# Optimization experiments

Measured on AMD Instinct MI355X. Metric: run time of the kernel, lower is better.

Reference implementation:

```python
"""One hybrid decoder layer: parallel Mamba-2 SSD and stick-breaking attention branches merged by per-channel sigmoid gates (Griffin-style), followed by a causal ConvFFN.

Inputs : x (BATCH, SEQ, D_MODEL) float32 plus per-layer parameters stacked on a leading DEPTH axis.
Output : (BATCH, SEQ, D_MODEL).

Layer:
  u   = RMSNorm(x)
  P   = u @ w_in  -> [z | x_ssm, B, C | dt | q | k | v | gate logits]
  y1  = W_ssm_out( GroupRMSNorm( SSD(conv(x_ssm,B,C), dt) * silu(z) ) )
  y2  = W_att_out( StickBreaking(QKnorm(q), QKnorm(k), v) )
  x   = x + W_o( sigmoid(g1) * y1 + sigmoid(g2) * y2 )
  x   = x + W_down( silu(dwconv3(u2 W_a)) * (u2 W_b) ),  u2 = RMSNorm(x)
"""
import math
import jax, jax.numpy as jnp
from jax import lax
import numpy as np

D_MODEL = 2048
BATCH = 2
SEQ = 4096
DEPTH = 1

SSM_EXPAND = 2
D_INNER = SSM_EXPAND * D_MODEL
SSM_HEAD_DIM = 64
SSM_HEADS = D_INNER // SSM_HEAD_DIM
SSM_GROUPS = 8
SSM_HEADS_PER_GROUP = SSM_HEADS // SSM_GROUPS
SSM_STATE = 128
SSM_CONV = 4
SSM_CONV_DIM = D_INNER + 2 * SSM_GROUPS * SSM_STATE
CHUNK = 128
SB_HEADS = 16
SB_HEAD_DIM = 128
SB_WIDTH = SB_HEADS * SB_HEAD_DIM
Q_BLOCK = 128
N_BRANCHES = 2
FFN_DIM = 5632
FFN_CONV = 3
EPS = 1e-6

_SPLIT_SIZES = [D_INNER, SSM_CONV_DIM, SSM_HEADS, SB_WIDTH, SB_WIDTH, SB_WIDTH, N_BRANCHES * D_MODEL]
D_IN_PROJ = sum(_SPLIT_SIZES)
SPLIT_IDX = [int(v) for v in np.cumsum(_SPLIT_SIZES)[:-1]]


def rms_norm(x, w):
    xf = x.astype(jnp.float32)
    y = xf * lax.rsqrt(jnp.mean(xf * xf, axis=-1, keepdims=True) + EPS)
    return (y * w.astype(jnp.float32)).astype(x.dtype)


def causal_dwconv(x, w, b):
    K = w.shape[0]
    S = x.shape[1]
    xp = jnp.pad(x, ((0, 0), (K - 1, 0), (0, 0)))
    y = b
    for k in range(K):
        y = y + w[k] * xp[:, k:k + S, :]
    return y


def ssd_chunked(x, dt, a_neg, Bm, Cm):
    """Mamba-2 SSD, chunked form.
    x (b,l,h,p), dt (b,l,h), a_neg (h), Bm/Cm (b,l,g,n) -> y (b,l,h,p)."""
    b, l, h, p = x.shape
    G, E, N = SSM_GROUPS, SSM_HEADS_PER_GROUP, SSM_STATE
    nc = l // CHUNK
    dtype = x.dtype
    xc = x.reshape(b, nc, CHUNK, G, E, p)
    dtc = dt.reshape(b, nc, CHUNK, G, E)
    Bc = Bm.reshape(b, nc, CHUNK, G, N)
    Cc = Cm.reshape(b, nc, CHUNK, G, N)
    a = dtc.astype(jnp.float32) * a_neg.reshape(G, E).astype(jnp.float32)
    a = jnp.moveaxis(a, 2, -1)
    acs = jnp.cumsum(a, axis=-1)
    idx = jnp.arange(CHUNK)
    causal = idx[:, None] >= idx[None, :]
    seg = acs[..., :, None] - acs[..., None, :]
    Lmat = jnp.exp(jnp.where(causal, seg, -jnp.inf)).astype(dtype)
    xdt = xc * dtc[..., None]
    cb = jnp.einsum('bcqgn,bcsgn->bcgqs', Cc, Bc)
    y_diag = jnp.einsum('bcgqs,bcgeqs,bcsgep->bcqgep', cb, Lmat, xdt)
    decay_states = jnp.exp(acs[..., -1:] - acs).astype(dtype)
    states = jnp.einsum('bcsgn,bcges,bcsgep->bcgepn', Bc, decay_states, xdt)
    chunk_decay = jnp.exp(acs[..., -1]).astype(dtype)

    def step(hstate, inp):
        s_c, d_c = inp
        return hstate * d_c[..., None, None] + s_c, hstate

    h0 = jnp.zeros((b, G, E, p, N), dtype)
    _, prev = lax.scan(step, h0, (jnp.moveaxis(states, 1, 0), jnp.moveaxis(chunk_decay, 1, 0)))
    prev = jnp.moveaxis(prev, 0, 1)
    y_off = jnp.einsum('bcqgn,bcgepn,bcgeq->bcqgep', Cc, prev, jnp.exp(acs).astype(dtype))
    return (y_diag + y_off).reshape(b, l, h, p)


def stick_breaking_attention(q, k, v):
    """q,k,v (b,h,S,d). A[t,s] = sigmoid(z_ts) * prod_{s<j<t} (1 - sigmoid(z_tj)), s < t."""
    b, h, S, d = q.shape
    nb = S // Q_BLOCK
    scale = 1.0 / math.sqrt(d)
    key_pos = jnp.arange(S)

    def block(i):
        start = i * Q_BLOCK
        qb = lax.dynamic_slice_in_dim(q, start, Q_BLOCK, axis=2)
        z = jnp.einsum('bhqd,bhkd->bhqk', qb, k).astype(jnp.float32) * scale
        q_pos = start + jnp.arange(Q_BLOCK)
        mask = key_pos[None, :] < q_pos[:, None]
        log_beta = jax.nn.log_sigmoid(z)
        log_keep = jnp.where(mask, jax.nn.log_sigmoid(-z), 0.0)
        later = lax.cumsum(log_keep, axis=log_keep.ndim - 1, reverse=True) - log_keep
        att = jnp.where(mask, jnp.exp(log_beta + later), 0.0)
        return jnp.einsum('bhqk,bhkd->bhqd', att.astype(v.dtype), v)

    out = lax.map(block, jnp.arange(nb))
    return jnp.moveaxis(out, 0, 2).reshape(b, h, S, d)


def setup_inputs(seed: int = 0) -> dict:
    key = jax.random.key(seed)
    ks = jax.random.split(key, 24)
    f32 = jnp.float32
    L = DEPTH

    def nrm(k, shape, scale):
        return jax.random.normal(k, shape, f32) * scale

    x = jax.random.normal(ks[0], (BATCH, SEQ, D_MODEL), f32)
    norm1_w = 1.0 + nrm(ks[1], (L, D_MODEL), 0.01)
    w_in = nrm(ks[2], (L, D_MODEL, D_IN_PROJ), D_MODEL ** -0.5)
    conv_ssm_w = nrm(ks[3], (L, SSM_CONV, SSM_CONV_DIM), SSM_CONV ** -0.5)
    conv_ssm_b = nrm(ks[4], (L, SSM_CONV_DIM), 0.01)
    dt0 = jnp.exp(jax.random.uniform(ks[5], (L, SSM_HEADS), f32, math.log(1e-3), math.log(1e-1)))
    dt_bias = dt0 + jnp.log(-jnp.expm1(-dt0))
    a_log = jnp.log(jax.random.uniform(ks[6], (L, SSM_HEADS), f32, 1.0, 16.0))
    d_skip = 1.0 + nrm(ks[7], (L, SSM_HEADS), 0.01)
    ssm_norm_w = 1.0 + nrm(ks[8], (L, D_INNER), 0.01)
    q_norm_w = 1.0 + nrm(ks[9], (L, SB_HEAD_DIM), 0.01)
    k_norm_w = 1.0 + nrm(ks[10], (L, SB_HEAD_DIM), 0.01)
    gate_b = nrm(ks[11], (L, N_BRANCHES * D_MODEL), 0.01)
    w_ssm_out = nrm(ks[12], (L, D_INNER, D_MODEL), D_INNER ** -0.5)
    w_att_out = nrm(ks[13], (L, SB_WIDTH, D_MODEL), SB_WIDTH ** -0.5)
    w_o = nrm(ks[14], (L, D_MODEL, D_MODEL), D_MODEL ** -0.5)
    norm2_w = 1.0 + nrm(ks[15], (L, D_MODEL), 0.01)
    w_up = nrm(ks[16], (L, D_MODEL, 2 * FFN_DIM), D_MODEL ** -0.5)
    conv_ffn_w = nrm(ks[17], (L, FFN_CONV, FFN_DIM), FFN_CONV ** -0.5)
    conv_ffn_b = nrm(ks[18], (L, FFN_DIM), 0.01)
    w_down = nrm(ks[19], (L, FFN_DIM, D_MODEL), FFN_DIM ** -0.5)
    return {"x": x, "norm1_w": norm1_w, "w_in": w_in, "conv_ssm_w": conv_ssm_w,
            "conv_ssm_b": conv_ssm_b, "dt_bias": dt_bias, "a_log": a_log, "d_skip": d_skip,
            "ssm_norm_w": ssm_norm_w, "q_norm_w": q_norm_w, "k_norm_w": k_norm_w,
            "gate_b": gate_b, "w_ssm_out": w_ssm_out, "w_att_out": w_att_out, "w_o": w_o,
            "norm2_w": norm2_w, "w_up": w_up, "conv_ffn_w": conv_ffn_w,
            "conv_ffn_b": conv_ffn_b, "w_down": w_down}


def reference(x, norm1_w, w_in, conv_ssm_w, conv_ssm_b, dt_bias, a_log, d_skip,
              ssm_norm_w, q_norm_w, k_norm_w, gate_b, w_ssm_out, w_att_out, w_o,
              norm2_w, w_up, conv_ffn_w, conv_ffn_b, w_down):
    b, S, _ = x.shape
    for l in range(DEPTH):
        u = rms_norm(x, norm1_w[l])
        proj = u @ w_in[l]
        z, xbc, dt_raw, q, k, v, gate_logits = jnp.split(proj, SPLIT_IDX, axis=-1)

        xbc = jax.nn.silu(causal_dwconv(xbc, conv_ssm_w[l], conv_ssm_b[l]))
        xs, Bm, Cm = jnp.split(xbc, [D_INNER, D_INNER + SSM_GROUPS * SSM_STATE], axis=-1)
        dt = jax.nn.softplus(dt_raw + dt_bias[l])
        a_neg = -jnp.exp(a_log[l])
        xs_h = xs.reshape(b, S, SSM_HEADS, SSM_HEAD_DIM)
        y = ssd_chunked(xs_h, dt, a_neg,
                        Bm.reshape(b, S, SSM_GROUPS, SSM_STATE),
                        Cm.reshape(b, S, SSM_GROUPS, SSM_STATE))
        y = y + d_skip[l][:, None] * xs_h
        y = y.reshape(b, S, D_INNER) * jax.nn.silu(z)
        y = rms_norm(y.reshape(b, S, SSM_GROUPS, D_INNER // SSM_GROUPS),
                     ssm_norm_w[l].reshape(SSM_GROUPS, D_INNER // SSM_GROUPS)).reshape(b, S, D_INNER)
        y_ssm = y @ w_ssm_out[l]

        qh = rms_norm(q.reshape(b, S, SB_HEADS, SB_HEAD_DIM), q_norm_w[l]).transpose(0, 2, 1, 3)
        kh = rms_norm(k.reshape(b, S, SB_HEADS, SB_HEAD_DIM), k_norm_w[l]).transpose(0, 2, 1, 3)
        vh = v.reshape(b, S, SB_HEADS, SB_HEAD_DIM).transpose(0, 2, 1, 3)
        att = stick_breaking_attention(qh, kh, vh)
        y_att = att.transpose(0, 2, 1, 3).reshape(b, S, SB_WIDTH) @ w_att_out[l]

        gates = jax.nn.sigmoid(gate_logits + gate_b[l]).reshape(b, S, N_BRANCHES, D_MODEL)
        mixed = gates[:, :, 0, :] * y_ssm + gates[:, :, 1, :] * y_att
        x = x + mixed @ w_o[l]

        u2 = rms_norm(x, norm2_w[l])
        up = u2 @ w_up[l]
        a_in, g_in = jnp.split(up, [FFN_DIM], axis=-1)
        a_in = causal_dwconv(a_in, conv_ffn_w[l], conv_ffn_b[l])
        x = x + (jax.nn.silu(a_in) * g_in) @ w_down[l]
    return x
```

## Files before the change

### kernel.hip

```cpp
#include <hip/hip_runtime.h>
#include <hip/hip_cooperative_groups.h>
#include <cstdio>
#include <cstdint>
namespace cg = cooperative_groups;
#ifndef MK_N_LAUNCHES
#define MK_N_LAUNCHES 1
#endif
#include <hip/hip_runtime.h>
#include <cstdio>
#include <cstdint>
namespace pg8 {
#define PG8_LAS __attribute__((address_space(3)))
typedef unsigned short bf16_t;
typedef short bf16x8 __attribute__((ext_vector_type(8)));
typedef float f32x4 __attribute__((ext_vector_type(4)));
typedef unsigned u32x4 __attribute__((ext_vector_type(4)));
constexpr int BM = 256, BK = 64, HALF = 128, HTB = HALF * BK * 2  , STAGE_BYTES = 8 * HTB, NXCD = 8, WGM = 8;

__host__ __device__ __forceinline__ int lds_byte(int r, int c) { const int st = (r >> 4) * 2 + (c >> 5), rr = r & 15, cc = c & 31, ob = rr * 64 + cc * 2; return st * 1024 + (ob ^ (((ob >> 9) & 1) << 5)); }
__host__ __device__ __forceinline__ void stage_rc(int b, int& R, int& C) { const int st = b / 1024, sb = b % 1024, swz = sb ^ (((sb >> 9) & 1) << 5); R = (st >> 1) * 16 + swz / 64; C = (st & 1) * 32 + (swz % 64) / 2; }
__host__ __device__ __forceinline__ int perm32(int rho) { const int n = rho >> 4, i = rho & 15; return 8 * (i >> 2) + 4 * n + (i & 3); }

struct Unit { int pm, pn; };
struct Gemm { const bf16_t* A; const bf16_t* Bt; int M, N, K; };
// ... 31 lines not shown
                if (MODE == 4) rs = __builtin_amdgcn_rsqf(rowss[row] * (1.0f / 2048.0f) + 1e-6f);
#pragma unroll
                for (int bj = 0; bj < 2; ++bj) {
                    const int col = col0 + bj * HALF; const size_t off = (size_t)row * ldc + col;
                    f32x4 v0 = acc[ai][bj][m][0], v1 = acc[ai][bj][m][1];
                    if (MODE == 1 || MODE == 2) {
                        const u32x4 gw = *(const u32x4*)(G + (size_t)row * ldg + gcol0 + col);
                        const f32x4 b0 = *(const f32x4*)(gb + col), b1 = *(const f32x4*)(gb + col + 4);
                        f32x4 s0, s1;
                        s0[0] = sigmoidf_(bflo(gw[0]) + b0[0]); s0[1] = sigmoidf_(bfhi(gw[0]) + b0[1]); s0[2] = sigmoidf_(bflo(gw[1]) + b0[2]); s0[3] = sigmoidf_(bfhi(gw[1]) + b0[3]);
                        s1[0] = sigmoidf_(bflo(gw[2]) + b1[0]); s1[1] = sigmoidf_(bfhi(gw[2]) + b1[1]); s1[2] = sigmoidf_(bflo(gw[3]) + b1[2]); s1[3] = sigmoidf_(bfhi(gw[3]) + b1[3]);
                        v0 = v0 * s0; v1 = v1 * s1;
                        if (MODE == 1) { *(f32x4*)(T1 + off) = v0; *(f32x4*)(T1 + off + 4) = v1; }
                        else { v0 = v0 + *(const f32x4*)(T1 + off); v1 = v1 + *(const f32x4*)(T1 + off + 4); }
                    }
                    if (MODE == 3) {
                        v0 = v0 + *(const f32x4*)(X0 + off); v1 = v1 + *(const f32x4*)(X0 + off + 4);
                        *(f32x4*)(T1 + off) = v0; *(f32x4*)(T1 + off + 4) = v1;
                        ssq += (v0[0] * v0[0] + v0[1] * v0[1]) + (v0[2] * v0[2] + v0[3] * v0[3]) + (v1[0] * v1[0] + v1[1] * v1[1]) + (v1[2] * v1[2] + v1[3] * v1[3]);
                        v0 = v0 * *(const f32x4*)(gb + col); v1 = v1 * *(const f32x4*)(gb + col + 4);
                    }
                    if (MODE == 4) { v0 = v0 * rs; v1 = v1 * rs; }
                    if (MODE == 5) {
                        v0 = v0 + *(const f32x4*)(T1 + off); v1 = v1 + *(const f32x4*)(T1 + off + 4);
                        *(f32x4*)(T1 + off) = v0; *(f32x4*)(T1 + off + 4) = v1;
                    }
                    if (MODE == 0 || MODE == 2 || MODE == 3 || MODE == 4) {
                        u32x4 w; w.x = cvt_pk_bf16(v0[0], v0[1]); w.y = cvt_pk_bf16(v0[2], v0[3]); w.z = cvt_pk_bf16(v1[0], v1[1]); w.w = cvt_pk_bf16(v1[2], v1[3]);
                        *(u32x4*)(O + off) = w;
                    }
                }
                if (MODE == 3) { ssq += __shfl_xor(ssq, 16); ssq += __shfl_xor(ssq, 32); if (fq == 0) atomicAdd(rowss + row, ssq); }
            }
    }
};

template <class Epi, class Sched, bool ALIGN_EPI = false, bool SP2 = false>
__device__ __forceinline__ void gemm_phase(PG8_LAS unsigned char* lds, const Gemm g, const Sched& S, const Epi& E) {
    const int tid = threadIdx.x, wid = __builtin_amdgcn_readfirstlane(tid >> 6), lane = tid & 63, wr = wid >> 2, wc = wid & 3, fr = lane & 15, fq = lane >> 4;
    const int K = g.K, nt = K / BK;
    unsigned voffA[2], voffB[2];
#pragma unroll
    for (int i = 0; i < 2; ++i) { int R, C; stage_rc(tid * 16 + i * 8192, R, C); const int Rb = Epi::PERM ? ((R & ~31) + perm32(R & 31)) : R;
        voffA[i] = (unsigned)(R * K + C) * 2u; voffB[i] = (unsigned)(Rb * K + C) * 2u; }
    const size_t kstep = (size_t)(BK * 2);
    const size_t hstep = (size_t)HALF * K * 2;
    const size_t tstep = 2 * hstep;
    const unsigned ldsw = (unsigned)wid * 1024u;
    const int aoff = lds_byte(wr * 64 + fr, fq * 8), boff = lds_byte(wc * 32 + fr, fq * 8);
#define PG8_SA(b, h) (((b) * 2 + (h)) * HTB)
#define PG8_SB(b, h) ((4 + (b) * 2 + (h)) * HTB)
#define PG8_STAGE(bufoff, gbase, voff) do { _Pragma("unroll") for (int _i = 0; _i < 2; ++_i) \
        __builtin_amdgcn_global_load_lds((const unsigned*)((const char*)(gbase) + (voff)[_i]), (PG8_LAS unsigned*)(lds + (bufoff) + ldsw + _i * 8192), 16, 0, 0); } while (0)
#define PG8_LDA(dst, b, h) do { _Pragma("unroll") for (int m = 0; m < 4; ++m) _Pragma("unroll") for (int k = 0; k < 2; ++k) dst[m][k] = *(const PG8_LAS bf16x8*)(lds + PG8_SA(b, h) + aoff + m * 2048 + k * 1024); } while (0)
#define PG8_LDB(dst, b, h) do { _Pragma("unroll") for (int n = 0; n < 2; ++n) _Pragma("unroll") for (int k = 0; k < 2; ++k) dst[n][k] = *(const PG8_LAS bf16x8*)(lds + PG8_SB(b, h) + boff + n * 2048 + k * 1024); } while (0)
#define PG8_MMA(ai, bj, At, Bt) do { __builtin_amdgcn_s_setprio(1); _Pragma("unroll") for (int m = 0; m < 4; ++m) _Pragma("unroll") for (int n = 0; n < 2; ++n) _Pragma("unroll") for (int k = 0; k < 2; ++k) \
        acc[ai][bj][m][n] = __builtin_amdgcn_mfma_f32_16x16x32_bf16(Bt[n][k], At[m][k], acc[ai][bj][m][n], 0, 0, 0); __builtin_amdgcn_s_setprio(0); } while (0)
#define PG8_WAIT_V(n) asm volatile("s_waitcnt vmcnt(" #n ")" ::: "memory")
#define PG8_WAIT_L(n) asm volatile("s_waitcnt lgkmcnt(" #n ")" ::: "memory")
#define PG8_BAR __builtin_amdgcn_s_barrier()
#define PG8_SCHED __builtin_amdgcn_sched_barrier(0)
    Unit cur, nxt; int ui = 0;
    if (!S.next(0, cur)) return;
    f32x4 acc[2][2][4][2];
#pragma unroll
    for (int a = 0; a < 2; ++a)
// ... 74 lines not shown
    if constexpr (!ALIGN_EPI) { if (wr == 0) PG8_BAR; }
    PG8_BAR;
    if constexpr (Epi::AFTER_DRAIN) { E.fused(acc, cur, wr, wc, fr, fq, lds, wid, lane); S.done(cur); }
#undef PG8_SA
#undef PG8_SB
#undef PG8_STAGE
#undef PG8_LDA
#undef PG8_LDB
#undef PG8_MMA
#undef PG8_WAIT_V
#undef PG8_WAIT_L
#undef PG8_BAR
#undef PG8_SCHED
}
}

#define DI __device__ __forceinline__
#define LAS __attribute__((address_space(3)))
typedef unsigned short bf16_t;
typedef short bf16x8 __attribute__((ext_vector_type(8)));
typedef short s16x4 __attribute__((ext_vector_type(4)));
typedef float f32x4 __attribute__((ext_vector_type(4)));
typedef float f32x16 __attribute__((ext_vector_type(16)));
typedef unsigned u32x4 __attribute__((ext_vector_type(4)));
typedef LAS unsigned char* lptr;
constexpr int NTHR = 512, NWAVES = 8;
constexpr int BATCH = 2, SEQ = 4096, DM = 2048, MTOK = BATCH * SEQ;
constexpr int DIN = 4096, NPROJ = 20736;
constexpr int OFF_Z = 0, OFF_XBC = 4096, OFF_Q = 10240, OFF_K = 12288, OFF_V = 14336, OFF_G = 16384, OFF_DT = 20480;
constexpr int FFN = 5632, NUP = 2 * FFN;
constexpr float EPS = 1e-6f;
constexpr size_t MiB = 1u << 20;
constexpr size_t WS_CTL = 0, WS_WIN = 1 * MiB, WS_WSSM = 82 * MiB, WS_WATT = 98 * MiB, WS_WO = 106 * MiB, WS_WUP = 114 * MiB, WS_WDN = 158 * MiB,
                 WS_U = 180 * MiB, WS_Y = 212 * MiB, WS_PROJ = 276 * MiB, WS_END = 600 * MiB;
constexpr size_t WS_ST = WS_WIN  , WS_MIX = WS_WIN  , WS_UP = WS_PROJ  , WS_H = WS_PROJ + 176 * MiB  ;
constexpr size_t CTL_ROWSS = 0, CTL_CD = 65536, CTL_BAR = 131072, CTL_BAR_BYTES = 16384;
constexpr int LDS_BYTES = 150 * 1024;

DI unsigned pk2(float lo, float hi) { return pg8::cvt_pk_bf16(lo, hi); }
DI float bflo(unsigned w) { return __uint_as_float(w << 16); }
DI float bfhi(unsigned w) { return __uint_as_float(w & 0xffff0000u); }
DI float bf1(bf16_t h) { return __uint_as_float((unsigned)h << 16); }
DI float wave_sum(float v) {
#pragma unroll
    for (int o = 1; o < 64; o <<= 1) v += __shfl_xor(v, o);
    return v;
}
DI float siluf_(float v) { return v / (1.0f + __expf(-v)); }
DI float softplusf_(float v) { return fmaxf(v, 0.f) + log1pf(__expf(-fabsf(v))); }
#define MFMA32(a, b, c) __builtin_amdgcn_mfma_f32_32x32x16_bf16((a), (b), (c), 0, 0, 0)
DI int crow(int r, int hi) { return (r & 3) + 8 * (r >> 2) + 4 * hi; }
typedef short v4i16_t __attribute__((ext_vector_type(4)));
DI s16x4 trread(lptr p) { return __builtin_bit_cast(s16x4, __builtin_amdgcn_ds_read_tr16_b64_v4i16((LAS v4i16_t*)p)); }
DI bf16x8 trfrag(lptr plo, lptr phi) { const s16x4 a = trread(plo), b = trread(phi); return __builtin_shufflevector(a, b, 0, 1, 2, 3, 4, 5, 6, 7); }
DI int tr_off(int lane, int rs) { const int i = lane & 15; return (i >> 2) * rs + (((lane >> 4) & 1) * 16 + (i & 3) * 4) * 2; }

struct Args { const float* in[20]; float* out; unsigned char* ws; int ph_lo, ph_hi; };

DI void p0_transpose_item(const float* W, int K, int N, bf16_t* WT, LAS float* scr, int item, int lane, bool winmap) {
    const int nblk = N / 32, kb = item / nblk, nb = item % nblk, k0 = 64 * kb, n0 = 32 * nb;
    int d0 = n0;
    if (winmap) { if (n0 >= 10304) d0 = n0 - 64; else if (n0 >= 10240) d0 = OFF_DT + (n0 - 10240); }
#pragma unroll 8
    for (int i = 0; i < 32; ++i) { const int kk = 2 * i + (lane >> 5); scr[kk * 33 + (lane & 31)] = W[(size_t)(k0 + kk) * N + n0 + (lane & 31)]; }
    asm volatile("s_waitcnt lgkmcnt(0)" ::: "memory");
    const int c = lane & 7;
#pragma unroll
    for (int j = 0; j < 4; ++j) { const int n = (lane >> 3) + 8 * j; const LAS float* s = scr + (8 * c) * 33 + n;
        u32x4 o; o.x = pk2(s[0 * 33], s[1 * 33]); o.y = pk2(s[2 * 33], s[3 * 33]); o.z = pk2(s[4 * 33], s[5 * 33]); o.w = pk2(s[6 * 33], s[7 * 33]);
        *(u32x4*)(WT + (size_t)(d0 + n) * K + k0 + 8 * c) = o; }
    asm volatile("s_waitcnt lgkmcnt(0)" ::: "memory");
}
DI void p0_prologue(const Args& a, lptr lds, int vcu, int G) {
    const int tid = threadIdx.x, lane = tid & 63, wave = tid >> 6;
    unsigned char* ws = a.ws;
    LAS float* scr = (LAS float*)(lds + wave * 16384);
    const int gw = vcu * NWAVES + wave, NGW = G * NWAVES;
    const int gt = blockIdx.x * NTHR + tid, NGT = G * NTHR;
    for (int i = gt; i < MTOK; i += NGT) ((float*)(ws + WS_CTL + CTL_ROWSS))[i] = 0.f;
    { u32x4* p = (u32x4*)((bf16_t*)(ws + WS_WIN) + (size_t)20544 * DM); const int n16 = 192 * DM * 2 / 16; for (int i = gt; i < n16; i += NGT) p[i] = (u32x4){0u, 0u, 0u, 0u}; }
    constexpr int I_IN = (DM / 64) * (20544 / 32), I_SSM = (DIN / 64) * (DM / 32), I_ATT = (DM / 64) * (DM / 32), I_O = I_ATT, I_UP = (DM / 64) * (NUP / 32), I_DN = (FFN / 64) * (DM / 32);
    constexpr int NITEMS = I_IN + I_SSM + I_ATT + I_O + I_UP + I_DN;
    for (int it = gw; it < NITEMS; it += NGW) {
        int r = it;
        if (r < I_IN)  { p0_transpose_item(a.in[2], DM, 20544, (bf16_t*)(ws + WS_WIN), scr, r, lane, true); continue; } r -= I_IN;
        if (r < I_SSM) { p0_transpose_item(a.in[12], DIN, DM, (bf16_t*)(ws + WS_WSSM), scr, r, lane, false); continue; } r -= I_SSM;
        if (r < I_ATT) { p0_transpose_item(a.in[13], DM, DM, (bf16_t*)(ws + WS_WATT), scr, r, lane, false); continue; } r -= I_ATT;
        if (r < I_O)   { p0_transpose_item(a.in[14], DM, DM, (bf16_t*)(ws + WS_WO), scr, r, lane, false); continue; } r -= I_O;
        if (r < I_UP)  { p0_transpose_item(a.in[16], DM, NUP, (bf16_t*)(ws + WS_WUP), scr, r, lane, false); continue; } r -= I_UP;
        p0_transpose_item(a.in[19], FFN, DM, (bf16_t*)(ws + WS_WDN), scr, r, lane, false);
    }
    const float* x = a.in[0]; const float* nw = a.in[1]; bf16_t* U = (bf16_t*)(ws + WS_U);
    for (int m = gw; m < MTOK; m += NGW) {
        const f32x4* xr = (const f32x4*)(x + (size_t)m * DM) + lane;
        f32x4 v[8]; float s = 0.f;
#pragma unroll
        for (int j = 0; j < 8; ++j) { v[j] = xr[64 * j]; s += (v[j].x * v[j].x + v[j].y * v[j].y) + (v[j].z * v[j].z + v[j].w * v[j].w); }
        const float r = 1.0f / sqrtf(wave_sum(s) * (1.0f / DM) + EPS);
        unsigned long long* o8 = (unsigned long long*)(U + (size_t)m * DM) + lane;
#pragma unroll
        for (int j = 0; j < 8; ++j) { const f32x4 w = ((const f32x4*)nw)[64 * j + lane];
            o8[64 * j] = (unsigned long long)pk2(v[j].x * r * w.x, v[j].y * r * w.y) | ((unsigned long long)pk2(v[j].z * r * w.z, v[j].w * r * w.w) << 32); }
    }
}

template <int NT> DI void conv_load(u32x4 (&raw)[NT + 3], const bf16_t* srow, int seq0, int col, int t0) {
#pragma unroll
    for (int i = 0; i < NT + 3; ++i) { const int t = t0 - 3 + i; const bool ok = (seq0 + t) >= 0; raw[i] = *(const u32x4*)(srow + (ptrdiff_t)(ok ? t : 0) * NPROJ + col); if (!ok) raw[i] = (u32x4){0u, 0u, 0u, 0u}; }
}
template <int NT> DI void conv_compute(const u32x4 (&raw)[NT + 3], int col, const float* cw, const float* cb, int t0, lptr dst, int rs, int dbyte, const LAS float* scale) {
    const int ch = col - OFF_XBC;
    float w[4][8], bs[8], h0[8], h1[8], h2[8];
#pragma unroll
    for (int k = 0; k < 4; ++k) { const f32x4 a = *(const f32x4*)(cw + (size_t)k * 6144 + ch), b = *(const f32x4*)(cw + (size_t)k * 6144 + ch + 4);
        w[k][0] = a.x; w[k][1] = a.y; w[k][2] = a.z; w[k][3] = a.w; w[k][4] = b.x; w[k][5] = b.y; w[k][6] = b.z; w[k][7] = b.w; }
    { const f32x4 a = *(const f32x4*)(cb + ch), b = *(const f32x4*)(cb + ch + 4); bs[0] = a.x; bs[1] = a.y; bs[2] = a.z; bs[3] = a.w; bs[4] = b.x; bs[5] = b.y; bs[6] = b.z; bs[7] = b.w; }
#define CV_UNPACK(dstv, r_) do { dstv[0] = bflo(r_.x); dstv[1] = bfhi(r_.x); dstv[2] = bflo(r_.y); dstv[3] = bfhi(r_.y); dstv[4] = bflo(r_.z); dstv[5] = bfhi(r_.z); dstv[6] = bflo(r_.w); dstv[7] = bfhi(r_.w); } while (0)
    CV_UNPACK(h0, raw[0]); CV_UNPACK(h1, raw[1]); CV_UNPACK(h2, raw[2]);
#pragma unroll
    for (int tt = 0; tt < NT; ++tt) {
        float cur[8], y[8]; CV_UNPACK(cur, raw[3 + tt]);
        const float sc = scale ? scale[t0 + tt] : 1.0f;
#pragma unroll
// ... 281 lines not shown
            for (int pb = 0; pb < 2; ++pb) { lptr p = Xn + (16 * ks + 8 * hi) * RSX + (hl * 64 + 32 * pb) * 2 + tro_x; const bf16x8 xf = trfrag(p, p + 4 * RSX); acc[pb] = MFMA32(af, xf, acc[pb]); }
        }
        const float dsk = a.in[7][head];
#pragma unroll
        for (int pb = 0; pb < 2; ++pb)
#pragma unroll
            for (int i = 0; i < 16; ++i) { const int qq = 32 * qbk + crow(i, hi), col = e * 64 + 32 * pb + r32;
                const float xv = bf1(*(const LAS bf16_t*)(Xn + qq * RSX + (hl * 64 + 32 * pb + r32) * 2));
                const float y = acc[pb][i] + dsk * xv;
                Y[(row0 + qq) * DIN + g * 512 + col] = (bf16_t)(pk2(y, 0.f) & 0xffffu); }
    }
    __builtin_amdgcn_fence(__ATOMIC_RELEASE, "workgroup");
    __syncthreads();
    __builtin_amdgcn_fence(__ATOMIC_ACQUIRE, "workgroup");
    { const float* nw = a.in[8] + g * 512 + lane * 8; const f32x4 w0 = *(const f32x4*)nw, w1 = *(const f32x4*)(nw + 4);
      for (int t4 = wid * 16; t4 < wid * 16 + 16; t4 += 4) {
        u32x4 yv[4], zv[4];
#pragma unroll
        for (int k = 0; k < 4; ++k) { yv[k] = *(const u32x4*)(Y + (row0 + t4 + k) * DIN + g * 512 + lane * 8); zv[k] = *(const u32x4*)(srow + (size_t)(t4 + k) * NPROJ + OFF_Z + g * 512 + lane * 8); }
#pragma unroll
        for (int k = 0; k < 4; ++k) {
            float f[8] = {bflo(yv[k].x), bfhi(yv[k].x), bflo(yv[k].y), bfhi(yv[k].y), bflo(yv[k].z), bfhi(yv[k].z), bflo(yv[k].w), bfhi(yv[k].w)};
            const float zz[8] = {bflo(zv[k].x), bfhi(zv[k].x), bflo(zv[k].y), bfhi(zv[k].y), bflo(zv[k].z), bfhi(zv[k].z), bflo(zv[k].w), bfhi(zv[k].w)};
            float ss = 0.f;
#pragma unroll
            for (int j = 0; j < 8; ++j) { f[j] *= siluf_(zz[j]); ss += f[j] * f[j]; }
            const float rn = 1.0f / sqrtf(wave_sum(ss) * (1.0f / 512.0f) + EPS);
            u32x4 o; o.x = pk2(f[0] * rn * w0.x, f[1] * rn * w0.y); o.y = pk2(f[2] * rn * w0.z, f[3] * rn * w0.w); o.z = pk2(f[4] * rn * w1.x, f[5] * rn * w1.y); o.w = pk2(f[6] * rn * w1.z, f[7] * rn * w1.w);
            *(u32x4*)(Y + (row0 + t4 + k) * DIN + g * 512 + lane * 8) = o; }
      } }
    __syncthreads();
}

DI void ffn_gate(const Args& a) {
    const bf16_t* UP = (const bf16_t*)(a.ws + WS_UP); bf16_t* H = (bf16_t*)(a.ws + WS_H);
    const float* cw = a.in[17]; const float* cb = a.in[18];
    constexpr int NCC = FFN / 8, RUN = 8, NRUN = SEQ / RUN, NIT = BATCH * NRUN * NCC;
    for (int it = blockIdx.x * NTHR + threadIdx.x; it < NIT; it += gridDim.x * NTHR) {
        const int cc = it % NCC, rr = it / NCC, b = rr / NRUN, t0 = (rr % NRUN) * RUN, col = cc * 8;
        const bf16_t* src = UP + ((size_t)b * SEQ + t0) * NUP + col;
        u32x4 ra[RUN + 2], rg[RUN];
#pragma unroll
        for (int i = 0; i < RUN + 2; ++i) { const int t = i - 2; const bool ok = (t0 + t) >= 0; ra[i] = *(const u32x4*)(src + (ptrdiff_t)(ok ? t : 0) * NUP); if (!ok) ra[i] = (u32x4){0u, 0u, 0u, 0u}; }
#pragma unroll
        for (int i = 0; i < RUN; ++i) rg[i] = *(const u32x4*)(src + (size_t)i * NUP + FFN);
        float w[3][8], bs[8], h0[8], h1[8];
#pragma unroll
        for (int k = 0; k < 3; ++k) { const f32x4 x0 = *(const f32x4*)(cw + (size_t)k * FFN + col), x1 = *(const f32x4*)(cw + (size_t)k * FFN + col + 4);
            w[k][0] = x0.x; w[k][1] = x0.y; w[k][2] = x0.z; w[k][3] = x0.w; w[k][4] = x1.x; w[k][5] = x1.y; w[k][6] = x1.z; w[k][7] = x1.w; }
        { const f32x4 x0 = *(const f32x4*)(cb + col), x1 = *(const f32x4*)(cb + col + 4); bs[0] = x0.x; bs[1] = x0.y; bs[2] = x0.z; bs[3] = x0.w; bs[4] = x1.x; bs[5] = x1.y; bs[6] = x1.z; bs[7] = x1.w; }
#define FG_UNPACK(dstv, r_) do { dstv[0] = bflo(r_.x); dstv[1] = bfhi(r_.x); dstv[2] = bflo(r_.y); dstv[3] = bfhi(r_.y); dstv[4] = bflo(r_.z); dstv[5] = bfhi(r_.z); dstv[6] = bflo(r_.w); dstv[7] = bfhi(r_.w); } while (0)
        FG_UNPACK(h0, ra[0]); FG_UNPACK(h1, ra[1]);
#pragma unroll
        for (int tt = 0; tt < RUN; ++tt) {
            float cur[8], gv[8], y[8]; FG_UNPACK(cur, ra[2 + tt]); FG_UNPACK(gv, rg[tt]);
#pragma unroll
            for (int j = 0; j < 8; ++j) { const float v = bs[j] + w[0][j] * h0[j] + w[1][j] * h1[j] + w[2][j] * cur[j]; y[j] = siluf_(v) * gv[j]; h0[j] = h1[j]; h1[j] = cur[j]; }
            u32x4 o; o.x = pk2(y[0], y[1]); o.y = pk2(y[2], y[3]); o.z = pk2(y[4], y[5]); o.w = pk2(y[6], y[7]);
            *(u32x4*)(H + ((size_t)b * SEQ + t0 + tt) * FFN + col) = o;
        }
#undef FG_UNPACK
    }
}

typedef __attribute__((address_space(1))) unsigned gu32;
#define XB_TMO      128
#define XB_XCNT(j)  (256  + 64 * (j))
#define XB_XSUB(j)  (1280 + 64 * (j))
#define XB_XGEN(j)  (2304 + 64 * (j))
#define XB_TOP      3328
#define XB_TOPGEN   3392
#define XCD_BAR_WORDS 3456
#define XB_SPIN_CAP (1u << 18)

__device__ __forceinline__ unsigned xb_ld(unsigned* p)              { return __hip_atomic_load(p, __ATOMIC_RELAXED, __HIP_MEMORY_SCOPE_AGENT); }
__device__ __forceinline__ unsigned xb_add(unsigned* p, unsigned v) { return __hip_atomic_fetch_add(p, v, __ATOMIC_RELAXED, __HIP_MEMORY_SCOPE_AGENT); }
__device__ __forceinline__ unsigned xb_xcc_id() { return (unsigned)__builtin_amdgcn_s_getreg((3 << 11) | 20) & 0xFu; }
#define XB_SPIN(cond, bar) do { unsigned _sp = 0; while (cond) { __builtin_amdgcn_s_sleep(1); \
    if ((++_sp & 255u) == 0u) { if (xb_ld(&(bar)[XB_TMO])) break; if (_sp > XB_SPIN_CAP) { atomicAdd(&(bar)[XB_TMO], 1u); break; } } } } while (0)

struct XcdBarrier {
    unsigned* bar; unsigned x;
    volatile LAS unsigned* st;
};

__device__ __forceinline__ XcdBarrier xcd_barrier_post(unsigned* bar, volatile LAS unsigned* st) {
    XcdBarrier b; b.bar = bar; b.x = xb_xcc_id(); b.st = st;
    if (threadIdx.x == 0) (void)xb_add(&bar[XB_XCNT(b.x)], 1u);
    return b;
}
__device__ __forceinline__ void xcd_barrier_complete(unsigned* bar, unsigned x, unsigned& nloc, unsigned& nx) {
    const unsigned G = gridDim.x * gridDim.y * gridDim.z;
    unsigned sum, cnt, mine, sp = 0u;
    for (;;) {
// ... 74 lines not shown
#endif
    SEAM(1);
    if (IN(2)) {
        REP(10) { REPSYNC(); for (int v = vcu; v < 256; v += G) { const int bh = v >> 3, s = v & 7;
            attn_unit(args, lds, bh >> 4, bh & 15, 15 - s); attn_unit(args, lds, bh >> 4, bh & 15, s); } }
        REP(11) { REPSYNC(); for (int u = vcu; u < 512; u += G) ssd_states_unit(args, lds, u >> 8, (u >> 3) & 31, u & 7); }
    }
    SEAM(2);
    if (IN(3)) ssd_scan(args);
    SEAM(3);
    REP(4) { REPSYNC(); if (IN(4)) { for (int u = vcu; u < 512; u += G) ssd_out_unit(args, lds, u >> 8, (u >> 3) & 31, u & 7); } }
    SEAM(4);
#define RUN_P5() do { if (IN(5)) { \
        { pg8::Gemm g{(const bf16_t*)(ws + WS_Y), (const bf16_t*)(ws + WS_WSSM), MTOK, DM, DIN}; pg8::StaticOrder S; S.init(MTOK, DM, G, bx); \
          pg8::Epi<1> E{nullptr, args.out, nullptr, (const bf16_t*)(ws + WS_PROJ), args.in[11], nullptr, DM, NPROJ, OFF_G}; \
          pg8::gemm_phase<pg8::Epi<1>, pg8::StaticOrder, true, true>(lds, g, S, E); } \
        __syncthreads(); \
        { pg8::Gemm g{(const bf16_t*)(ws + WS_U), (const bf16_t*)(ws + WS_WATT), MTOK, DM, DM}; pg8::StaticOrder S; S.init(MTOK, DM, G, bx); \
          pg8::Epi<2> E{(bf16_t*)(ws + WS_MIX), args.out, nullptr, (const bf16_t*)(ws + WS_PROJ), args.in[11] + DM, nullptr, DM, NPROJ, OFF_G + DM}; \
          pg8::gemm_phase<pg8::Epi<2>, pg8::StaticOrder, true, true>(lds, g, S, E); } } } while (0)
    RUN_P5();
#if (PHREP >> 5) & 1
    xcd_barrier(bar); RUN_P5();
#endif
    SEAM(5);
    if (IN(6)) {
        pg8::Gemm g{(const bf16_t*)(ws + WS_MIX), (const bf16_t*)(ws + WS_WO), MTOK, DM, DM}; pg8::StaticOrder S; S.init(MTOK, DM, G, bx);
        pg8::Epi<3> E{(bf16_t*)(ws + WS_U), args.out, args.in[0], nullptr, args.in[15], (float*)(ws + WS_CTL + CTL_ROWSS), DM, 0, 0};
        pg8::gemm_phase<pg8::Epi<3>, pg8::StaticOrder, true, true>(lds, g, S, E);
    }
    SEAM(6);
#define RUN_P7() do { if (IN(7)) { \
        pg8::Gemm g{(const bf16_t*)(ws + WS_U), (const bf16_t*)(ws + WS_WUP), MTOK, NUP, DM}; pg8::StaticOrder S; S.init(MTOK, NUP, G, bx); \
        pg8::Epi<4> E{(bf16_t*)(ws + WS_UP), nullptr, nullptr, nullptr, nullptr, (float*)(ws + WS_CTL + CTL_ROWSS), NUP, 0, 0}; \
        pg8::gemm_phase<pg8::Epi<4>, pg8::StaticOrder, true, true>(lds, g, S, E); } } while (0)
    RUN_P7();
#if (PHREP >> 7) & 1
    xcd_barrier(bar); RUN_P7();
#endif
    SEAM(7);
    REP(8) { REPSYNC(); if (IN(8)) ffn_gate(args); }
    SEAM(8);
    if (IN(9)) {
        pg8::Gemm g{(const bf16_t*)(ws + WS_H), (const bf16_t*)(ws + WS_WDN), MTOK, DM, FFN}; pg8::StaticOrder S; S.init(MTOK, DM, G, bx);
        pg8::Epi<5> E{nullptr, args.out, nullptr, nullptr, nullptr, nullptr, DM, 0, 0};
        pg8::gemm_phase<pg8::Epi<5>, pg8::StaticOrder, true, true>(lds, g, S, E);
    }
#undef IN
#undef SEAM
}

extern "C" void kernel_launch(void* const* d_in, const int* in_sizes, int n_in, void* d_out, int out_size, void* d_ws, size_t ws_size, hipStream_t stream) {
    static int grid = 0;
    if (grid == 0) {
        if (n_in != 20 || out_size != MTOK * DM || ws_size < WS_END) { fprintf(stderr, "kernel_launch: unexpected shapes (n_in %d out %d ws %zu)\n", n_in, out_size, ws_size); grid = -1; return; }
        int dev = 0, cus = 0, per_cu = 0;
        hipGetDevice(&dev); hipDeviceGetAttribute(&cus, hipDeviceAttributeMultiprocessorCount, dev);
        if (hipFuncSetAttribute((const void*)mk_fwd, hipFuncAttributeMaxDynamicSharedMemorySize, LDS_BYTES) != hipSuccess) { fprintf(stderr, "kernel_launch: hipFuncSetAttribute failed\n"); grid = -1; return; }
        if (hipOccupancyMaxActiveBlocksPerMultiprocessor(&per_cu, (const void*)mk_fwd, NTHR, LDS_BYTES) != hipSuccess || per_cu < 1) { fprintf(stderr, "kernel_launch: occupancy query says %d\n", per_cu); per_cu = 1; }
        (void)hipGetLastError();
        grid = cus * 1;
        fprintf(stderr, "kernel_launch: grid %d (cus %d, per_cu %d)\n", grid, cus, per_cu);
    }
    if (grid < 0) return;
    Args a{};
    for (int i = 0; i < 20; ++i) a.in[i] = (const float*)d_in[i];
    a.out = (float*)d_out; a.ws = (unsigned char*)d_ws;
#if MK_N_LAUNCHES == 1
    if (hipMemsetAsync((char*)d_ws + WS_CTL + CTL_BAR, 0, CTL_BAR_BYTES, stream) != hipSuccess) { fprintf(stderr, "kernel_launch: memset of the barrier words failed\n"); return; }
    a.ph_lo = 0; a.ph_hi = 10;
    void* kargs[] = {&a};
    hipError_t e = hipLaunchCooperativeKernel((const void*)mk_fwd, dim3(grid), dim3(NTHR), kargs, LDS_BYTES, stream);
    if (e != hipSuccess) fprintf(stderr, "kernel_launch: cooperative launch failed: %s\n", hipGetErrorString(e));
#else
// ... 4 lines not shown
```

Before: 1.841 ms.

## Fuse FFN causal conv and SiLU gating into the up-projection GEMM epilogue

The W_up weight columns are interleaved so each 256-wide output tile holds matching 'a' and 'g' columns. The GEMM epilogue then applies RMS scaling, the causal depthwise conv (neighbour rows fetched with DPP rotations), SiLU and gating, and writes H directly. The old full-size UP intermediate and its pass through the separate gate kernel are removed. Rows at 64-row block boundaries are saved to small fp32 side buffers and finished by a light fixup pass, which adds extra epilogue arithmetic and a reliance on the lane-to-row mapping being correct.

After: 1.783 ms. 1.03x faster.

```diff
diff --git a/kernel.hip b/kernel.hip
--- a/kernel.hip
+++ b/kernel.hip
@@ -87,6 +87,58 @@
                 }
                 if (MODE == 3) { ssq += __shfl_xor(ssq, 16); ssq += __shfl_xor(ssq, 32); if (fq == 0) atomicAdd(rowss + row, ssq); }
             }
+    }
+};
+
+__device__ __forceinline__ float dpp_ror1(float v) { return __builtin_bit_cast(float, __builtin_amdgcn_update_dpp(0, __builtin_bit_cast(int, v), 0x121, 0xf, 0xf, false)); }
+__device__ __forceinline__ float dpp_ror2(float v) { return __builtin_bit_cast(float, __builtin_amdgcn_update_dpp(0, __builtin_bit_cast(int, v), 0x122, 0xf, 0xf, false)); }
+struct EpiFfn {
+    static constexpr bool PERM = true, AFTER_DRAIN = false;
+    bf16_t* H; const float* rowss; const float* cw; const float* cb; float* SBHA; float* SBHG; float* SBT;
+    __device__ __forceinline__ void operator()(const f32x4 (&acc)[2][2][4][2], const Unit& u, int wr, int wc, int fr, int fq) const {
+        constexpr int F = 5632;
+        const int j0 = u.pn * HALF + wc * 32 + 8 * fq;
+        float w0[8], w1[8], w2[8], bs[8];
+#pragma unroll
+        for (int h = 0; h < 2; ++h) { const f32x4 a = *(const f32x4*)(cw + j0 + 4 * h), b = *(const f32x4*)(cw + F + j0 + 4 * h), c = *(const f32x4*)(cw + 2 * F + j0 + 4 * h), d = *(const f32x4*)(cb + j0 + 4 * h);
+#pragma unroll
+            for (int k = 0; k < 4; ++k) { w0[4 * h + k] = a[k]; w1[4 * h + k] = b[k]; w2[4 * h + k] = c[k]; bs[4 * h + k] = d[k]; } }
+#pragma unroll
+        for (int ai = 0; ai < 2; ++ai) {
+            const int R0 = u.pm * BM + ai * HALF + wr * 64, blk = R0 >> 6;
+            float ap[8];
+#pragma unroll
+            for (int k = 0; k < 8; ++k) ap[k] = 0.f;
+#pragma unroll
+            for (int m = 0; m < 4; ++m) {
+                const int row = R0 + 16 * m + fr;
+                const float rs = __builtin_amdgcn_rsqf(rowss[row] * (1.0f / 2048.0f) + 1e-6f);
+                float av[8], gv[8], hv[8];
+#pragma unroll
+                for (int k = 0; k < 4; ++k) { av[k] = acc[ai][0][m][0][k] * rs; av[4 + k] = acc[ai][0][m][1][k] * rs; gv[k] = acc[ai][1][m][0][k] * rs; gv[4 + k] = acc[ai][1][m][1][k] * rs; }
+#pragma unroll
+                for (int k = 0; k < 8; ++k) {
+                    const float s1 = dpp_ror1(av[k]), s2 = dpp_ror2(av[k]), p1 = dpp_ror1(ap[k]), p2 = dpp_ror2(ap[k]);
+                    const float a1 = fr >= 1 ? s1 : p1, a2 = fr >= 2 ? s2 : p2;
+                    const float v = bs[k] + w0[k] * a2 + w1[k] * a1 + w2[k] * av[k];
+                    hv[k] = v / (1.0f + __expf(-v)) * gv[k];
+                }
+                if (m > 0 || fr >= 2) {
+                    u32x4 w; w.x = cvt_pk_bf16(hv[0], hv[1]); w.y = cvt_pk_bf16(hv[2], hv[3]); w.z = cvt_pk_bf16(hv[4], hv[5]); w.w = cvt_pk_bf16(hv[6], hv[7]);
+                    *(u32x4*)(H + (size_t)row * F + j0) = w;
+                } else {
+                    const size_t o = ((size_t)blk * 2 + fr) * F + j0;
+                    *(f32x4*)(SBHA + o) = (f32x4){av[0], av[1], av[2], av[3]}; *(f32x4*)(SBHA + o + 4) = (f32x4){av[4], av[5], av[6], av[7]};
+                    *(f32x4*)(SBHG + o) = (f32x4){gv[0], gv[1], gv[2], gv[3]}; *(f32x4*)(SBHG + o + 4) = (f32x4){gv[4], gv[5], gv[6], gv[7]};
+                }
+                if (m == 3 && fr >= 14) {
+                    const size_t o = ((size_t)blk * 2 + (fr - 14)) * F + j0;
+                    *(f32x4*)(SBT + o) = (f32x4){av[0], av[1], av[2], av[3]}; *(f32x4*)(SBT + o + 4) = (f32x4){av[4], av[5], av[6], av[7]};
+                }
+#pragma unroll
+                for (int k = 0; k < 8; ++k) ap[k] = av[k];
+            }
+        }
     }
 };
 
@@ -227,8 +279,9 @@
 constexpr float EPS = 1e-6f;
 constexpr size_t MiB = 1u << 20;
 constexpr size_t WS_CTL = 0, WS_WIN = 1 * MiB, WS_WSSM = 82 * MiB, WS_WATT = 98 * MiB, WS_WO = 106 * MiB, WS_WUP = 114 * MiB, WS_WDN = 158 * MiB,
-                 WS_U = 180 * MiB, WS_Y = 212 * MiB, WS_PROJ = 276 * MiB, WS_END = 600 * MiB;
-constexpr size_t WS_ST = WS_WIN  , WS_MIX = WS_WIN  , WS_UP = WS_PROJ  , WS_H = WS_PROJ + 176 * MiB  ;
+                 WS_U = 180 * MiB, WS_Y = 212 * MiB, WS_PROJ = 276 * MiB, WS_SB = 600 * MiB  , WS_END = 618 * MiB;
+constexpr size_t WS_ST = WS_WIN  , WS_MIX = WS_WIN  , WS_H = WS_PROJ  ;
+constexpr size_t SB_STRIDE = (size_t)(MTOK / 64) * 2 * FFN * 4;
 constexpr size_t CTL_ROWSS = 0, CTL_CD = 65536, CTL_BAR = 131072, CTL_BAR_BYTES = 16384;
 constexpr int LDS_BYTES = 150 * 1024;
 
@@ -252,10 +305,11 @@
 
 struct Args { const float* in[20]; float* out; unsigned char* ws; int ph_lo, ph_hi; };
 
-DI void p0_transpose_item(const float* W, int K, int N, bf16_t* WT, LAS float* scr, int item, int lane, bool winmap) {
+DI void p0_transpose_item(const float* W, int K, int N, bf16_t* WT, LAS float* scr, int item, int lane, int map) {
     const int nblk = N / 32, kb = item / nblk, nb = item % nblk, k0 = 64 * kb, n0 = 32 * nb;
     int d0 = n0;
-    if (winmap) { if (n0 >= 10304) d0 = n0 - 64; else if (n0 >= 10240) d0 = OFF_DT + (n0 - 10240); }
+    if (map == 1) { if (n0 >= 10304) d0 = n0 - 64; else if (n0 >= 10240) d0 = OFF_DT + (n0 - 10240); }
+    if (map == 2) { const int g_ = n0 >= FFN, n1 = n0 - g_ * FFN; d0 = 256 * (n1 >> 7) + 128 * g_ + (n1 & 127); }
 #pragma unroll 8
     for (int i = 0; i < 32; ++i) { const int kk = 2 * i + (lane >> 5); scr[kk * 33 + (lane & 31)] = W[(size_t)(k0 + kk) * N + n0 + (lane & 31)]; }
     asm volatile("s_waitcnt lgkmcnt(0)" ::: "memory");
@@ -278,12 +332,12 @@
     constexpr int NITEMS = I_IN + I_SSM + I_ATT + I_O + I_UP + I_DN;
     for (int it = gw; it < NITEMS; it += NGW) {
         int r = it;
-        if (r < I_IN)  { p0_transpose_item(a.in[2], DM, 20544, (bf16_t*)(ws + WS_WIN), scr, r, lane, true); continue; } r -= I_IN;
-        if (r < I_SSM) { p0_transpose_item(a.in[12], DIN, DM, (bf16_t*)(ws + WS_WSSM), scr, r, lane, false); continue; } r -= I_SSM;
-        if (r < I_ATT) { p0_transpose_item(a.in[13], DM, DM, (bf16_t*)(ws + WS_WATT), scr, r, lane, false); continue; } r -= I_ATT;
-        if (r < I_O)   { p0_transpose_item(a.in[14], DM, DM, (bf16_t*)(ws + WS_WO), scr, r, lane, false); continue; } r -= I_O;
-        if (r < I_UP)  { p0_transpose_item(a.in[16], DM, NUP, (bf16_t*)(ws + WS_WUP), scr, r, lane, false); continue; } r -= I_UP;
-        p0_transpose_item(a.in[19], FFN, DM, (bf16_t*)(ws + WS_WDN), scr, r, lane, false);
+        if (r < I_IN)  { p0_transpose_item(a.in[2], DM, 20544, (bf16_t*)(ws + WS_WIN), scr, r, lane, 1); continue; } r -= I_IN;
+        if (r < I_SSM) { p0_transpose_item(a.in[12], DIN, DM, (bf16_t*)(ws + WS_WSSM), scr, r, lane, 0); continue; } r -= I_SSM;
+        if (r < I_ATT) { p0_transpose_item(a.in[13], DM, DM, (bf16_t*)(ws + WS_WATT), scr, r, lane, 0); continue; } r -= I_ATT;
+        if (r < I_O)   { p0_transpose_item(a.in[14], DM, DM, (bf16_t*)(ws + WS_WO), scr, r, lane, 0); continue; } r -= I_O;
+        if (r < I_UP)  { p0_transpose_item(a.in[16], DM, NUP, (bf16_t*)(ws + WS_WUP), scr, r, lane, 2); continue; } r -= I_UP;
+        p0_transpose_item(a.in[19], FFN, DM, (bf16_t*)(ws + WS_WDN), scr, r, lane, 0);
     }
     const float* x = a.in[0]; const float* nw = a.in[1]; bf16_t* U = (bf16_t*)(ws + WS_U);
     for (int m = gw; m < MTOK; m += NGW) {
@@ -631,34 +685,24 @@
     __syncthreads();
 }
 
-DI void ffn_gate(const Args& a) {
-    const bf16_t* UP = (const bf16_t*)(a.ws + WS_UP); bf16_t* H = (bf16_t*)(a.ws + WS_H);
+DI void ffn_fixup(const Args& a) {
+    bf16_t* H = (bf16_t*)(a.ws + WS_H);
+    const float* SBHA = (const float*)(a.ws + WS_SB); const float* SBHG = (const float*)(a.ws + WS_SB + SB_STRIDE); const float* SBT = (const float*)(a.ws + WS_SB + 2 * SB_STRIDE);
     const float* cw = a.in[17]; const float* cb = a.in[18];
-    constexpr int NCC = FFN / 8, RUN = 8, NRUN = SEQ / RUN, NIT = BATCH * NRUN * NCC;
+    constexpr int NC4 = FFN / 4, NIT = (MTOK / 64) * 2 * NC4;
     for (int it = blockIdx.x * NTHR + threadIdx.x; it < NIT; it += gridDim.x * NTHR) {
-        const int cc = it % NCC, rr = it / NCC, b = rr / NRUN, t0 = (rr % NRUN) * RUN, col = cc * 8;
-        const bf16_t* src = UP + ((size_t)b * SEQ + t0) * NUP + col;
-        u32x4 ra[RUN + 2], rg[RUN];
-#pragma unroll
-        for (int i = 0; i < RUN + 2; ++i) { const int t = i - 2; const bool ok = (t0 + t) >= 0; ra[i] = *(const u32x4*)(src + (ptrdiff_t)(ok ? t : 0) * NUP); if (!ok) ra[i] = (u32x4){0u, 0u, 0u, 0u}; }
-#pragma unroll
-        for (int i = 0; i < RUN; ++i) rg[i] = *(const u32x4*)(src + (size_t)i * NUP + FFN);
-        float w[3][8], bs[8], h0[8], h1[8];
-#pragma unroll
-        for (int k = 0; k < 3; ++k) { const f32x4 x0 = *(const f32x4*)(cw + (size_t)k * FFN + col), x1 = *(const f32x4*)(cw + (size_t)k * FFN + col + 4);
-            w[k][0] = x0.x; w[k][1] = x0.y; w[k][2] = x0.z; w[k][3] = x0.w; w[k][4] = x1.x; w[k][5] = x1.y; w[k][6] = x1.z; w[k][7] = x1.w; }
-        { const f32x4 x0 = *(const f32x4*)(cb + col), x1 = *(const f32x4*)(cb + col + 4); bs[0] = x0.x; bs[1] = x0.y; bs[2] = x0.z; bs[3] = x0.w; bs[4] = x1.x; bs[5] = x1.y; bs[6] = x1.z; bs[7] = x1.w; }
-#define FG_UNPACK(dstv, r_) do { dstv[0] = bflo(r_.x); dstv[1] = bfhi(r_.x); dstv[2] = bflo(r_.y); dstv[3] = bfhi(r_.y); dstv[4] = bflo(r_.z); dstv[5] = bfhi(r_.z); dstv[6] = bflo(r_.w); dstv[7] = bfhi(r_.w); } while (0)
-        FG_UNPACK(h0, ra[0]); FG_UNPACK(h1, ra[1]);
-#pragma unroll
-        for (int tt = 0; tt < RUN; ++tt) {
-            float cur[8], gv[8], y[8]; FG_UNPACK(cur, ra[2 + tt]); FG_UNPACK(gv, rg[tt]);
-#pragma unroll
-            for (int j = 0; j < 8; ++j) { const float v = bs[j] + w[0][j] * h0[j] + w[1][j] * h1[j] + w[2][j] * cur[j]; y[j] = siluf_(v) * gv[j]; h0[j] = h1[j]; h1[j] = cur[j]; }
-            u32x4 o; o.x = pk2(y[0], y[1]); o.y = pk2(y[2], y[3]); o.z = pk2(y[4], y[5]); o.w = pk2(y[6], y[7]);
-            *(u32x4*)(H + ((size_t)b * SEQ + t0 + tt) * FFN + col) = o;
-        }
-#undef FG_UNPACK
+        const int c4 = it % NC4, rr = it / NC4, fr = rr & 1, blk = rr >> 1, col = c4 * 4, row = blk * 64 + fr;
+        const bool first = ((blk * 64) & (SEQ - 1)) == 0;
+        const f32x4 zero = {0.f, 0.f, 0.f, 0.f};
+        const f32x4 av = *(const f32x4*)(SBHA + ((size_t)blk * 2 + fr) * FFN + col), gv = *(const f32x4*)(SBHG + ((size_t)blk * 2 + fr) * FFN + col);
+        const f32x4 t0 = first ? zero : *(const f32x4*)(SBT + ((size_t)(blk - 1) * 2 + 0) * FFN + col), t1 = first ? zero : *(const f32x4*)(SBT + ((size_t)(blk - 1) * 2 + 1) * FFN + col);
+        const f32x4 h0 = *(const f32x4*)(SBHA + ((size_t)blk * 2 + 0) * FFN + col);
+        const f32x4 a1 = fr == 1 ? h0 : t1, a2 = fr == 1 ? t1 : t0;
+        const f32x4 w0 = *(const f32x4*)(cw + col), w1 = *(const f32x4*)(cw + FFN + col), w2 = *(const f32x4*)(cw + 2 * FFN + col), bs = *(const f32x4*)(cb + col);
+        float hv[4];
+#pragma unroll
+        for (int k = 0; k < 4; ++k) { const float v = bs[k] + w0[k] * a2[k] + w1[k] * a1[k] + w2[k] * av[k]; hv[k] = siluf_(v) * gv[k]; }
+        *(unsigned long long*)(H + (size_t)row * FFN + col) = (unsigned long long)pk2(hv[0], hv[1]) | ((unsigned long long)pk2(hv[2], hv[3]) << 32);
     }
 }
 
@@ -799,14 +843,14 @@
     SEAM(6);
 #define RUN_P7() do { if (IN(7)) { \
         pg8::Gemm g{(const bf16_t*)(ws + WS_U), (const bf16_t*)(ws + WS_WUP), MTOK, NUP, DM}; pg8::StaticOrder S; S.init(MTOK, NUP, G, bx); \
-        pg8::Epi<4> E{(bf16_t*)(ws + WS_UP), nullptr, nullptr, nullptr, nullptr, (float*)(ws + WS_CTL + CTL_ROWSS), NUP, 0, 0}; \
-        pg8::gemm_phase<pg8::Epi<4>, pg8::StaticOrder, true, true>(lds, g, S, E); } } while (0)
+        pg8::EpiFfn E{(bf16_t*)(ws + WS_H), (const float*)(ws + WS_CTL + CTL_ROWSS), args.in[17], args.in[18], (float*)(ws + WS_SB), (float*)(ws + WS_SB + SB_STRIDE), (float*)(ws + WS_SB + 2 * SB_STRIDE)}; \
+        pg8::gemm_phase<pg8::EpiFfn, pg8::StaticOrder, true, true>(lds, g, S, E); } } while (0)
     RUN_P7();
 #if (PHREP >> 7) & 1
     xcd_barrier(bar); RUN_P7();
 #endif
     SEAM(7);
-    REP(8) { REPSYNC(); if (IN(8)) ffn_gate(args); }
+    REP(8) { REPSYNC(); if (IN(8)) ffn_fixup(args); }
     SEAM(8);
     if (IN(9)) {
         pg8::Gemm g{(const bf16_t*)(ws + WS_H), (const bf16_t*)(ws + WS_WDN), MTOK, DM, FFN}; pg8::StaticOrder S; S.init(MTOK, DM, G, bx);
```
